# Kernel tuning notes

Hardware: AMD Instinct MI355X
Metric: run time of the kernel (lower is better)

The kernel has to match this reference:

```python
"""Hybrid decoder layer (Hymba-style parallel head groups) with adaLN conditioning.

Each layer has two sub-layers, both sandwich-normalised (RMSNorm before and after)
and modulated by a per-sequence conditioning vector c through adaLN shift/scale/gate:
  1) token-mixing sub-layer: one combined input projection whose columns are
     partitioned between
       A) sliding-window (128) grouped-query softmax attention with learned
          per-head sinks and partial rotary (first quarter of head dims),
          evaluated in banded 128-blocks;
       B) HGRN2 gated linear recurrence with state expansion (per-head 128x128
          state, forget gate with learned layer-wise lower bound), chunkwise form;
     the two head-group outputs are normalised, concatenated and sent through ONE
     output projection.
  2) channel-mixing sub-layer: dense squared-ReLU MLP (4 * D_MODEL hidden).

Inputs:  x (BATCH, SEQ, D_MODEL) float32, c (BATCH, D_MODEL) float32, weights.
Output:  (BATCH, SEQ, D_MODEL).
"""
import jax, jax.numpy as jnp
from jax import lax
import numpy as np

D_MODEL = 1024
BATCH = 16
SEQ = 2048
DEPTH = 1

MIX_WIDTH = D_MODEL
ATT_WIDTH = MIX_WIDTH // 2
HG_WIDTH = MIX_WIDTH - ATT_WIDTH
ATT_HEAD_DIM = 64
ATT_Q_HEADS = ATT_WIDTH // ATT_HEAD_DIM
ATT_KV_HEADS = 2
ATT_KV_COLS = ATT_KV_HEADS * ATT_HEAD_DIM
WINDOW = 128
ROPE_DIM = ATT_HEAD_DIM // 4
ROPE_THETA = 500000.0
HG_HEAD_DIM = 128
HG_HEADS = HG_WIDTH // HG_HEAD_DIM
HG_CHUNK = 32
IN_COLS = ATT_WIDTH + 2 * ATT_KV_COLS + 4 * HG_WIDTH
_SPLITS = list(np.cumsum([ATT_WIDTH, ATT_KV_COLS, ATT_KV_COLS, HG_WIDTH, HG_WIDTH, HG_WIDTH])[:].tolist())
D_FF = 4 * D_MODEL
N_MOD = 6
EPS = 1e-6


def rmsnorm(x, w):
    xf = x.astype(jnp.float32)
    y = xf * lax.rsqrt(jnp.mean(xf * xf, axis=-1, keepdims=True) + EPS)
    return (y * w.astype(jnp.float32)).astype(x.dtype)


def partial_rope(x):
    T = x.shape[1]
    half = ROPE_DIM // 2
    inv_freq = ROPE_THETA ** (-jnp.arange(0, ROPE_DIM, 2, dtype=jnp.float32) / ROPE_DIM)
    ang = jnp.arange(T, dtype=jnp.float32)[:, None] * inv_freq[None, :]
    cos = jnp.cos(ang)[None, :, None, :].astype(x.dtype)
    sin = jnp.sin(ang)[None, :, None, :].astype(x.dtype)
    x1, x2, rest = x[..., :half], x[..., half:ROPE_DIM], x[..., ROPE_DIM:]
    return jnp.concatenate([x1 * cos - x2 * sin, x2 * cos + x1 * sin, rest], axis=-1)


def sliding_window_sink_attention(q, k, v, sinks):
    B, T, Hq, D = q.shape
    nb = T // WINDOW
    G = Hq // ATT_KV_HEADS
    qb = q.reshape(B, nb, WINDOW, ATT_KV_HEADS, G, D)

    def band(a):
        ab = a.reshape(B, nb, WINDOW, ATT_KV_HEADS, D)
        prev = jnp.pad(ab, ((0, 0), (1, 0), (0, 0), (0, 0), (0, 0)))[:, :-1]
        return jnp.concatenate([prev, ab], axis=2)

    kk, vv = band(k), band(v)
    s = jnp.einsum('bnqhgd,bnkhd->bnhgqk', qb, kk).astype(jnp.float32) * (D ** -0.5)
    blk = jnp.arange(nb)[:, None]
    q_pos = blk * WINDOW + jnp.arange(WINDOW)[None, :]
    k_pos = (blk - 1) * WINDOW + jnp.arange(2 * WINDOW)[None, :]
    diff = q_pos[:, :, None] - k_pos[:, None, :]
    mask = (diff >= 0) & (diff < WINDOW) & (k_pos[:, None, :] >= 0)
    s = jnp.where(mask[None, :, None, None], s, jnp.finfo(jnp.float32).min)
    sink = sinks.astype(jnp.float32).reshape(ATT_KV_HEADS, G)[None, None, :, :, None, None]
    m = jnp.maximum(jnp.max(s, axis=-1, keepdims=True), sink)
    p = jnp.exp(s - m)
    p = p / (jnp.sum(p, axis=-1, keepdims=True) + jnp.exp(sink - m))
    o = jnp.einsum('bnhgqk,bnkhd->bnqhgd', p.astype(v.dtype), vv)
    return o.reshape(B, T, Hq * D)


def hgrn2_chunkwise(q, k, v, log_f):
    B, T, H, Dk = q.shape
    Dv = v.shape[-1]
    nc = T // HG_CHUNK

    def to_chunks(a):
        return a.astype(jnp.float32).reshape(B, nc, HG_CHUNK, H, a.shape[-1]).transpose(1, 0, 3, 2, 4)

    qc, kc, vc, gc = to_chunks(q), to_chunks(k), to_chunks(v), to_chunks(log_f)
    bc = jnp.cumsum(gc, axis=3)
    tri = jnp.tril(jnp.ones((HG_CHUNK, HG_CHUNK), dtype=bool))

    def step(S, inp):
        q_, k_, v_, b_ = inp
        b_last = b_[:, :, -1:, :]
        q_dec = q_ * jnp.exp(b_)
        k_dec = k_ * jnp.exp(-b_)
        a = jnp.where(tri, jnp.einsum('bhtk,bhsk->bhts', q_dec, k_dec), 0.0)
        o = jnp.einsum('bhts,bhsv->bhtv', a, v_) + jnp.einsum('bhtk,bhkv->bhtv', q_dec, S)
        S = S * jnp.exp(b_last[:, :, 0, :])[..., None] + \
            jnp.einsum('bhsk,bhsv->bhkv', k_ * jnp.exp(b_last - b_), v_)
        return S, o

    S0 = jnp.zeros((B, H, Dk, Dv), jnp.float32)
    _, o = lax.scan(step, S0, (qc, kc, vc, bc))
    return o.transpose(1, 0, 3, 2, 4).reshape(B, T, H, Dv)


def setup_inputs(seed: int = 0) -> dict:
    key = jax.random.key(seed)
    ks = jax.random.split(key, 17)
    f32 = jnp.float32

    def gain(k, shape):
        return (1.0 + 0.02 * jax.random.normal(k, shape)).astype(f32)

    return {
        "x": jax.random.normal(ks[0], (BATCH, SEQ, D_MODEL), f32),
        "c": jax.random.normal(ks[1], (BATCH, D_MODEL), f32),
        "w_ada": jax.random.normal(ks[2], (DEPTH, D_MODEL, N_MOD * D_MODEL), f32) * (0.5 * D_MODEL ** -0.5),
        "b_ada": jax.random.normal(ks[3], (DEPTH, N_MOD * D_MODEL), f32) * 0.02,
        "pre_w_mix": gain(ks[4], (DEPTH, D_MODEL)),
        "w_in": jax.random.normal(ks[5], (DEPTH, D_MODEL, IN_COLS), f32) * D_MODEL ** -0.5,
        "attn_sinks": jax.random.normal(ks[6], (DEPTH, ATT_Q_HEADS), f32) * 0.5,
        "attn_out_w": gain(ks[7], (DEPTH, ATT_WIDTH)),
        "lb_table": jax.random.normal(ks[8], (DEPTH + 1, HG_WIDTH), f32) * 0.1,
        "hg_norm_w": gain(ks[9], (DEPTH, HG_HEAD_DIM)),
        "w_out": jax.random.normal(ks[10], (DEPTH, MIX_WIDTH, D_MODEL), f32) * MIX_WIDTH ** -0.5,
        "post_w_mix": gain(ks[11], (DEPTH, D_MODEL)),
        "pre_w_mlp": gain(ks[12], (DEPTH, D_MODEL)),
        "w_up": jax.random.normal(ks[13], (DEPTH, D_MODEL, D_FF), f32) * D_MODEL ** -0.5,
        "w_down": jax.random.normal(ks[14], (DEPTH, D_FF, D_MODEL), f32) * D_FF ** -0.5,
        "post_w_mlp": gain(ks[15], (DEPTH, D_MODEL)),
    }


def reference(x, c, w_ada, b_ada, pre_w_mix, w_in, attn_sinks, attn_out_w, lb_table,
              hg_norm_w, w_out, post_w_mix, pre_w_mlp, w_up, w_down, post_w_mlp):
    B, T, _ = x.shape
    lb_p = jax.nn.softmax(lb_table.astype(jnp.float32), axis=0)
    lower_bounds = jnp.cumsum(lb_p, axis=0) - lb_p[0:1]
    c_act = jax.nn.silu(c)

    for l in range(DEPTH):
        mod = c_act @ w_ada[l] + b_ada[l]
        sh1, sc1, g1, sh2, sc2, g2 = [m[:, None, :] for m in jnp.split(mod, N_MOD, axis=-1)]

        h = rmsnorm(x, pre_w_mix[l]) * (1.0 + sc1) + sh1
        proj = h @ w_in[l]
        aq, ak, av, hq, hf, hi, hg = jnp.split(proj, _SPLITS, axis=-1)

        aq = partial_rope(aq.reshape(B, T, ATT_Q_HEADS, ATT_HEAD_DIM))
        ak = partial_rope(ak.reshape(B, T, ATT_KV_HEADS, ATT_HEAD_DIM))
        av = av.reshape(B, T, ATT_KV_HEADS, ATT_HEAD_DIM)
        attn = sliding_window_sink_attention(aq, ak, av, attn_sinks[l])
        attn = rmsnorm(attn, attn_out_w[l])

        lb = lower_bounds[l + 1].reshape(HG_HEADS, HG_HEAD_DIM)
        f = lb + (1.0 - lb) * jax.nn.sigmoid(hf.reshape(B, T, HG_HEADS, HG_HEAD_DIM).astype(jnp.float32))
        hq4 = jax.nn.silu(hq.reshape(B, T, HG_HEADS, HG_HEAD_DIM))
        hv4 = hi.reshape(B, T, HG_HEADS, HG_HEAD_DIM)
        rec = hgrn2_chunkwise(hq4, 1.0 - f, hv4, jnp.log(f)).astype(x.dtype)
        rec = rmsnorm(rec, hg_norm_w[l]) * jax.nn.silu(hg.reshape(B, T, HG_HEADS, HG_HEAD_DIM))
        rec = rec.reshape(B, T, HG_WIDTH)

        mix = jnp.concatenate([attn, rec], axis=-1) @ w_out[l]
        x = x + g1 * rmsnorm(mix, post_w_mix[l])

        h = rmsnorm(x, pre_w_mlp[l]) * (1.0 + sc2) + sh2
        u = jnp.square(jax.nn.relu(h @ w_up[l]))
        x = x + g2 * rmsnorm(u @ w_down[l], post_w_mlp[l])
    return x
```

## Files before the change

kernel.hip:

```cpp
#include <hip/hip_runtime.h>
#include <hip/hip_cooperative_groups.h>
#include <cstdio>
#include <cstdint>
namespace cg = cooperative_groups;
namespace pg8 {
#define PG8_LAS __attribute__((address_space(3)))
typedef unsigned short bf16_t;
typedef short bf16x8 __attribute__((ext_vector_type(8)));
typedef float f32x4 __attribute__((ext_vector_type(4)));
typedef unsigned u32x4 __attribute__((ext_vector_type(4)));
constexpr int BM = 256, BK = 64, HALF = 128, HTB = HALF * BK * 2  , STAGE_BYTES = 8 * HTB, NXCD = 8, WGM = 8;

__host__ __device__ __forceinline__ int lds_byte(int r, int c) { const int st = (r >> 4) * 2 + (c >> 5), rr = r & 15, cc = c & 31, ob = rr * 64 + cc * 2; return st * 1024 + (ob ^ (((ob >> 9) & 1) << 5)); }
__host__ __device__ __forceinline__ void stage_rc(int b, int& R, int& C) { const int st = b / 1024, sb = b % 1024, swz = sb ^ (((sb >> 9) & 1) << 5); R = (st >> 1) * 16 + swz / 64; C = (st & 1) * 32 + (swz % 64) / 2; }
__host__ __device__ __forceinline__ int perm32(int rho) { const int n = rho >> 4, i = rho & 15; return 8 * (i >> 2) + 4 * n + (i & 3); }

struct Unit { int pm, pn; };
struct Gemm { const bf16_t* A; const bf16_t* Bt; int M, N, K; };

struct StaticOrder {
    int nM, nN, nwg, G, c;
    __host__ __device__ void init(int M, int N, int G_, int c_) { nM = M / BM; nN = N / BM; nwg = nM * nN; G = G_; c = c_; }
    __host__ __device__ bool next(int i, Unit& u) const {
        const long L = (long)i * G + c; if (L >= nwg) return false;
// ... 67 lines not shown
#pragma unroll
            for (int m = 0; m < 4; ++m) { const int r = ai * HALF + wr * 64 + m * 16 + fr; float* rowp = O + (size_t)(u.pm * BM + r) * ldc + col0;
#pragma unroll
                for (int bj = 0; bj < 2; ++bj)
#pragma unroll
                    for (int n = 0; n < 2; ++n) *(f32x4*)(rowp + bj * HALF + n * 16) = acc[ai][bj][m][n]; }
    }
};
template <class Epi, class Sched, bool ALIGN_EPI = false, bool SP2 = false>
__device__ __forceinline__ void gemm_phase(PG8_LAS unsigned char* lds, const Gemm g, const Sched& S, const Epi& E) {
    const int tid = threadIdx.x, wid = __builtin_amdgcn_readfirstlane(tid >> 6), lane = tid & 63, wr = wid >> 2, wc = wid & 3, fr = lane & 15, fq = lane >> 4;
    const int K = g.K, nt = K / BK;
    unsigned voffA[2], voffB[2];
#pragma unroll
    for (int i = 0; i < 2; ++i) { int R, C; stage_rc(tid * 16 + i * 8192, R, C); const int Rb = Epi::PERM ? ((R & ~31) + perm32(R & 31)) : R;
        voffA[i] = (unsigned)(R * K + C) * 2u; voffB[i] = (unsigned)(Rb * K + C) * 2u; }
    const size_t kstep = (size_t)(BK * 2);
    const size_t hstep = (size_t)HALF * K * 2;
    const size_t tstep = 2 * hstep;
    const unsigned ldsw = (unsigned)wid * 1024u;
    const int aoff = lds_byte(wr * 64 + fr, fq * 8), boff = lds_byte(wc * 32 + fr, fq * 8);
#define PG8_SA(b, h) (((b) * 2 + (h)) * HTB)
#define PG8_SB(b, h) ((4 + (b) * 2 + (h)) * HTB)
#define PG8_STAGE(bufoff, gbase, voff) do { _Pragma("unroll") for (int _i = 0; _i < 2; ++_i) \
        __builtin_amdgcn_global_load_lds((const unsigned*)((const char*)(gbase) + (voff)[_i]), (PG8_LAS unsigned*)(lds + (bufoff) + ldsw + _i * 8192), 16, 0, 0); } while (0)
#define PG8_LDA(dst, b, h) do { _Pragma("unroll") for (int m = 0; m < 4; ++m) _Pragma("unroll") for (int k = 0; k < 2; ++k) dst[m][k] = *(const PG8_LAS bf16x8*)(lds + PG8_SA(b, h) + aoff + m * 2048 + k * 1024); } while (0)
#define PG8_LDB(dst, b, h) do { _Pragma("unroll") for (int n = 0; n < 2; ++n) _Pragma("unroll") for (int k = 0; k < 2; ++k) dst[n][k] = *(const PG8_LAS bf16x8*)(lds + PG8_SB(b, h) + boff + n * 2048 + k * 1024); } while (0)
#define PG8_MMA(ai, bj, At, Bt) do { __builtin_amdgcn_s_setprio(1); _Pragma("unroll") for (int m = 0; m < 4; ++m) _Pragma("unroll") for (int n = 0; n < 2; ++n) _Pragma("unroll") for (int k = 0; k < 2; ++k) \
        acc[ai][bj][m][n] = __builtin_amdgcn_mfma_f32_16x16x32_bf16(Bt[n][k], At[m][k], acc[ai][bj][m][n], 0, 0, 0); __builtin_amdgcn_s_setprio(0); } while (0)
#define PG8_WAIT_V(n) asm volatile("s_waitcnt vmcnt(" #n ")" ::: "memory")
#define PG8_WAIT_L(n) asm volatile("s_waitcnt lgkmcnt(" #n ")" ::: "memory")
#define PG8_BAR __builtin_amdgcn_s_barrier()
#define PG8_SCHED __builtin_amdgcn_sched_barrier(0)
    Unit cur, nxt; int ui = 0;
    if (!S.next(0, cur)) return;
    f32x4 acc[2][2][4][2];
#pragma unroll
    for (int a = 0; a < 2; ++a)
#pragma unroll
        for (int b = 0; b < 2; ++b)
#pragma unroll
            for (int m = 0; m < 4; ++m)
#pragma unroll
                for (int n = 0; n < 2; ++n) acc[a][b][m][n] = (f32x4){0.f, 0.f, 0.f, 0.f};
    bf16x8 At[4][2], B0[2][2], B1[2][2];
    const char* cA = (const char*)g.A + (size_t)cur.pm * tstep; const char* cB = (const char*)g.Bt + (size_t)cur.pn * tstep;
    S.a_ready(cur);
    if constexpr (SP2) {
        PG8_STAGE(PG8_SB(0, 0), cB, voffB); PG8_STAGE(PG8_SB(0, 1), cB + hstep, voffB); PG8_STAGE(PG8_SA(0, 0), cA, voffA); PG8_STAGE(PG8_SA(0, 1), cA + hstep, voffA);
        if (wr == 1) PG8_BAR;
        PG8_WAIT_V(2); PG8_BAR;
        PG8_STAGE(PG8_SB(1, 0), cB + kstep, voffB); PG8_STAGE(PG8_SA(1, 0), cA + kstep, voffA); PG8_STAGE(PG8_SB(1, 1), cB + hstep + kstep, voffB);
        PG8_WAIT_V(6); PG8_BAR;
    } else {
        PG8_STAGE(PG8_SB(0, 0), cB, voffB); PG8_STAGE(PG8_SA(0, 0), cA, voffA); PG8_STAGE(PG8_SB(0, 1), cB + hstep, voffB); PG8_STAGE(PG8_SA(0, 1), cA + hstep, voffA);
        if (wr == 1) PG8_BAR;
        PG8_WAIT_V(4); PG8_BAR;
        PG8_STAGE(PG8_SB(1, 0), cB + kstep, voffB); PG8_STAGE(PG8_SA(1, 0), cA + kstep, voffA); PG8_STAGE(PG8_SB(1, 1), cB + hstep + kstep, voffB);
        PG8_WAIT_V(6); PG8_BAR;
    }
    for (;;) {
        const bool has_next = S.next(ui + 1, nxt);
        const char* nA = has_next ? (const char*)g.A + (size_t)nxt.pm * tstep : cA; const char* nB = has_next ? (const char*)g.Bt + (size_t)nxt.pn * tstep : cB;
        for (int t = 0; t < nt; t += 2) {
            const bool last = (t == nt - 2);
            const char* a1 = cA + (size_t)(t + 1) * kstep;
            const char* a2 = last ? nA : cA + (size_t)(t + 2) * kstep; const char* b2 = last ? nB : cB + (size_t)(t + 2) * kstep;
            const char* a3 = a2 + kstep; const char* b3 = b2 + kstep;
            if (last && has_next) S.a_ready(nxt);
            if constexpr (SP2) {
            PG8_LDB(B0, 0, 0); PG8_LDB(B1, 0, 1); PG8_SCHED; PG8_LDA(At, 0, 0); PG8_STAGE(PG8_SA(1, 1), a1 + hstep, voffA);
            PG8_WAIT_V(8); PG8_WAIT_L(0); PG8_BAR; PG8_MMA(0, 0, At, B0); PG8_MMA(0, 1, At, B1); PG8_BAR; PG8_SCHED;
            PG8_LDA(At, 0, 1); PG8_STAGE(PG8_SB(0, 0), b2, voffB); PG8_STAGE(PG8_SB(0, 1), b2 + hstep, voffB); PG8_STAGE(PG8_SA(0, 0), a2, voffA);
            PG8_WAIT_V(8); PG8_WAIT_L(0); PG8_BAR; PG8_MMA(1, 0, At, B0); PG8_MMA(1, 1, At, B1); PG8_BAR; PG8_SCHED;
            PG8_LDB(B0, 1, 0); PG8_LDB(B1, 1, 1); PG8_SCHED; PG8_LDA(At, 1, 0); PG8_STAGE(PG8_SA(0, 1), a2 + hstep, voffA);
            PG8_WAIT_V(8); PG8_WAIT_L(0); PG8_BAR; PG8_MMA(0, 0, At, B0); PG8_MMA(0, 1, At, B1); PG8_BAR; PG8_SCHED;
            PG8_LDA(At, 1, 1); PG8_STAGE(PG8_SB(1, 0), b3, voffB); PG8_STAGE(PG8_SB(1, 1), b3 + hstep, voffB); PG8_STAGE(PG8_SA(1, 0), a3, voffA);
            PG8_WAIT_V(8); PG8_WAIT_L(0); PG8_BAR; PG8_MMA(1, 0, At, B0); PG8_MMA(1, 1, At, B1); PG8_BAR; PG8_SCHED;
            } else {
            PG8_LDB(B0, 0, 0); PG8_SCHED; PG8_LDA(At, 0, 0); PG8_STAGE(PG8_SA(1, 1), a1 + hstep, voffA);
            PG8_WAIT_L(8); PG8_BAR; PG8_WAIT_L(0); PG8_MMA(0, 0, At, B0); PG8_BAR; PG8_SCHED;
            PG8_LDB(B1, 0, 1); PG8_STAGE(PG8_SB(0, 0), b2, voffB);
            PG8_BAR; PG8_WAIT_L(0); PG8_MMA(0, 1, At, B1); PG8_BAR;
            PG8_LDA(At, 0, 1); PG8_STAGE(PG8_SA(0, 0), a2, voffA);
            PG8_BAR; PG8_WAIT_L(0); PG8_MMA(1, 0, At, B0); PG8_BAR; PG8_SCHED;
            PG8_STAGE(PG8_SB(0, 1), b2 + hstep, voffB);
            PG8_WAIT_V(6); PG8_BAR; PG8_MMA(1, 1, At, B1); PG8_BAR;
            PG8_LDB(B0, 1, 0); PG8_SCHED; PG8_LDA(At, 1, 0); PG8_STAGE(PG8_SA(0, 1), a2 + hstep, voffA);
            PG8_WAIT_L(8); PG8_BAR; PG8_WAIT_L(0); PG8_MMA(0, 0, At, B0); PG8_BAR; PG8_SCHED;
            PG8_LDB(B1, 1, 1); PG8_STAGE(PG8_SB(1, 0), b3, voffB);
            PG8_BAR; PG8_WAIT_L(0); PG8_MMA(0, 1, At, B1); PG8_BAR;
            PG8_LDA(At, 1, 1); PG8_STAGE(PG8_SA(1, 0), a3, voffA);
            PG8_BAR; PG8_WAIT_L(0); PG8_MMA(1, 0, At, B0); PG8_BAR; PG8_SCHED;
            PG8_STAGE(PG8_SB(1, 1), b3 + hstep, voffB);
            PG8_WAIT_V(6); PG8_BAR; PG8_MMA(1, 1, At, B1); PG8_BAR;
            }
        }
        if constexpr (ALIGN_EPI) { if (wr == 0) PG8_BAR; }
        if constexpr (!Epi::AFTER_DRAIN) { E(acc, cur, wr, wc, fr, fq); S.done(cur); }
        if (!has_next) break;
#pragma unroll
        for (int a = 0; a < 2; ++a)
#pragma unroll
            for (int b = 0; b < 2; ++b)
#pragma unroll
                for (int m = 0; m < 4; ++m)
#pragma unroll
                    for (int n = 0; n < 2; ++n) acc[a][b][m][n] = (f32x4){0.f, 0.f, 0.f, 0.f};
        cur = nxt; cA = nA; cB = nB; ++ui;
        if constexpr (ALIGN_EPI) { if (wr == 1) PG8_BAR; }
    }
    PG8_WAIT_V(0);
    if constexpr (!ALIGN_EPI) { if (wr == 0) PG8_BAR; }
    PG8_BAR;
    if constexpr (Epi::AFTER_DRAIN) { E.fused(acc, cur, wr, wc, fr, fq, lds, wid, lane); S.done(cur); }
#undef PG8_SA
#undef PG8_SB
#undef PG8_STAGE
#undef PG8_LDA
#undef PG8_LDB
#undef PG8_MMA
#undef PG8_WAIT_V
#undef PG8_WAIT_L
#undef PG8_BAR
#undef PG8_SCHED
}
}
#define LAS __attribute__((address_space(3)))
typedef unsigned short bf16_t;
typedef float f32x4 __attribute__((ext_vector_type(4)));
typedef float f32x2 __attribute__((ext_vector_type(2)));
typedef unsigned v4u __attribute__((ext_vector_type(4)));
typedef unsigned v2u __attribute__((ext_vector_type(2)));
constexpr int NB = 16, T = 2048, D = 1024, M = NB * T, PW = 3840, NIN = 2816, FF = 4096, NWAVES = 8, NTHR = 512;
constexpr int C_Q = 0, C_K = 512, C_V = 640, C_HQ = 768, C_HF = 1280, C_HI = 1792, C_HG = 2304, C_EP = 2816, C_K2 = 3328;
constexpr float EPS = 1e-6f;
constexpr size_t MiB = 1u << 20;
constexpr size_t WS_MOD = 1 * MiB, WS_ROPE = 1 * MiB + 512 * 1024, WS_WIN = 2 * MiB, WS_WOUT = 8 * MiB, WS_WUP = 10 * MiB, WS_WDN = 18 * MiB,
                 WS_H = 32 * MiB, WS_PROJ = 96 * MiB, WS_U = 96 * MiB, WS_MIX = 352 * MiB, WS_ARAW = 352 * MiB, WS_RRAW = 416 * MiB;
constexpr int LDS_BYTES = 147456;

__device__ __forceinline__ float bf2f(bf16_t v) { return __uint_as_float(((unsigned)v) << 16); }
__device__ __forceinline__ unsigned f2bf(float f) { unsigned u = __float_as_uint(f); return (u + 0x7fffu + ((u >> 16) & 1u)) >> 16; }
__device__ __forceinline__ unsigned pk2(float lo, float hi) { return f2bf(lo) | (f2bf(hi) << 16); }
__device__ __forceinline__ float silu_f(float v) { return v / (1.f + __expf(-v)); }
__device__ __forceinline__ float sigmoid_f(float v) { return 1.f / (1.f + __expf(-v)); }
__device__ __forceinline__ float wave_sum(float v) {
#pragma unroll
    for (int o = 1; o < 64; o <<= 1) v += __shfl_xor(v, o);
    return v;
}
__device__ __forceinline__ float dot4(f32x4 a) { return (a.x * a.x + a.y * a.y) + (a.z * a.z + a.w * a.w); }

struct Args { const float* in[16]; float* out; unsigned char* ws; };

__device__ __forceinline__ void p0_transpose_item(const float* W, int K, int N, bf16_t* WT, LAS float* scr, int item, int lane) {
    const int nblk = N / 32, kb = item / nblk, nb = item % nblk, k0 = 64 * kb, n0 = 32 * nb;
#pragma unroll 8
    for (int i = 0; i < 32; ++i) { const int kk = 2 * i + (lane >> 5); scr[kk * 33 + (lane & 31)] = W[(size_t)(k0 + kk) * N + n0 + (lane & 31)]; }
    asm volatile("s_waitcnt lgkmcnt(0)" ::: "memory");
    const int c = lane & 7;
#pragma unroll
    for (int j = 0; j < 4; ++j) { const int n = (lane >> 3) + 8 * j; const LAS float* s = scr + (8 * c) * 33 + n;
        v4u o; o.x = pk2(s[0 * 33], s[1 * 33]); o.y = pk2(s[2 * 33], s[3 * 33]); o.z = pk2(s[4 * 33], s[5 * 33]); o.w = pk2(s[6 * 33], s[7 * 33]);
        *(v4u*)(WT + (size_t)(n0 + n) * K + k0 + 8 * c) = o; }
    asm volatile("s_waitcnt lgkmcnt(0)" ::: "memory");
}

__device__ __forceinline__ void p0_prologue(const Args& a, LAS unsigned char* lds, int tid, int lane, int wave, int bid, int G) {
    unsigned char* ws = a.ws;
    LAS float* scr = (LAS float*)(lds + wave * 16384);
    const int gw = bid * NWAVES + wave, NGW = G * NWAVES;
    constexpr int I_IN = (D / 64) * (NIN / 32), I_OUT = (D / 64) * (D / 32), I_UP = (D / 64) * (FF / 32), I_DN = (FF / 64) * (D / 32);
    for (int it = gw; it < I_IN + I_OUT + I_UP + I_DN; it += NGW) {
        int r = it;
        if (r < I_IN) { p0_transpose_item(a.in[5], D, NIN, (bf16_t*)(ws + WS_WIN), scr, r, lane); continue; } r -= I_IN;
        if (r < I_OUT) { p0_transpose_item(a.in[10], D, D, (bf16_t*)(ws + WS_WOUT), scr, r, lane); continue; } r -= I_OUT;
        if (r < I_UP) { p0_transpose_item(a.in[13], D, FF, (bf16_t*)(ws + WS_WUP), scr, r, lane); continue; } r -= I_UP;
        p0_transpose_item(a.in[14], FF, D, (bf16_t*)(ws + WS_WDN), scr, r, lane);
    }
    for (int i = bid * NTHR + tid; i < T * 8; i += G * NTHR) {
        const int t = i >> 3, j = i & 7;
        const float inv = exp2f(-(float)j * 0.125f * log2f(500000.0f));
        const float ang = (float)t * inv;
        const double ad = (double)ang, r = ad - rint(ad * 0.15915494309189535) * 6.283185307179586;
        const float rf = (float)r;
        ((f32x2*)(ws + WS_ROPE))[i] = (f32x2){__cosf(rf), __sinf(rf)};
    }
    __syncthreads();
    if (bid < 96) {
        LAS float* sc = (LAS float*)lds;
        LAS float* red = (LAS float*)(lds + 65536);
        const float* c = a.in[1]; const float* w_ada = a.in[2]; const float* b_ada = a.in[3]; float* mod = (float*)(ws + WS_MOD);
        for (int i = tid; i < NB * D; i += NTHR) sc[i] = silu_f(c[i]);
        __syncthreads();
        for (int item = bid; item < 96; item += G) {
            const int n = item * 64 + lane;
            float acc[16];
#pragma unroll
            for (int b = 0; b < 16; ++b) acc[b] = 0.f;
            for (int k = wave * 128; k < wave * 128 + 128; ++k) { const float wv = w_ada[(size_t)k * (6 * D) + n];
#pragma unroll
                for (int b = 0; b < 16; ++b) acc[b] += sc[b * D + k] * wv; }
#pragma unroll
            for (int b = 0; b < 16; ++b) red[(wave * 16 + b) * 64 + lane] = acc[b];
            __syncthreads();
            for (int o = tid; o < 1024; o += NTHR) { const int b = o >> 6, l = o & 63; float s = b_ada[item * 64 + l];
#pragma unroll
                for (int w = 0; w < 8; ++w) s += red[(w * 16 + b) * 64 + l];
                mod[b * 6 * D + item * 64 + l] = s; }
            __syncthreads();
        }
    }
}


typedef short bf16x8 __attribute__((ext_vector_type(8)));
typedef short s16x4 __attribute__((ext_vector_type(4)));
typedef short v4i16_t __attribute__((ext_vector_type(4)));
typedef float f32x16 __attribute__((ext_vector_type(16)));
typedef float f32x2_t __attribute__((ext_vector_type(2))); typedef __bf16 bf16x2_t __attribute__((ext_vector_type(2)));
#define MFMA32(a, b, c) __builtin_amdgcn_mfma_f32_32x32x16_bf16((a), (b), (c), 0, 0, 0)
__device__ __forceinline__ int crow(int i, int h) { return (i & 3) + 8 * (i >> 2) + 4 * h; }
__device__ __forceinline__ s16x4 tr4(const LAS unsigned char* p) { return __builtin_bit_cast(s16x4, __builtin_amdgcn_ds_read_tr16_b64_v4i16((LAS v4i16_t*)p)); }
__device__ __forceinline__ unsigned cvtpk(float lo, float hi) { f32x2_t v = {lo, hi}; bf16x2_t b = __builtin_convertvector(v, bf16x2_t); return __builtin_bit_cast(unsigned, b); }
__device__ __forceinline__ bf16x8 pack8(float a0, float a1, float a2, float a3, float a4, float a5, float a6, float a7) {
    v4u p; p.x = cvtpk(a0, a1); p.y = cvtpk(a2, a3); p.z = cvtpk(a4, a5); p.w = cvtpk(a6, a7); return __builtin_bit_cast(bf16x8, p); }

struct EpiProj {
    static constexpr bool PERM = true, AFTER_DRAIN = false;
    bf16_t* O; const f32x2* cs; const float* lbt;
    __device__ __forceinline__ void operator()(const f32x4 (&acc)[2][2][4][2], const pg8::Unit& u, int wr, int wc, int fr, int fq) const {
        const int row0 = u.pm * 256 + wr * 64 + fr;
        const bool ropel = ((wc & 1) == 0) && fq < 2; const float sgn = fq == 0 ? -1.f : 1.f;
#pragma unroll
        for (int bj = 0; bj < 2; ++bj) {
            const int cb = u.pn * 256 + bj * 128;
            const int col0 = cb + wc * 32 + 8 * fq;
            const int kind = cb < 640 ? 1 : (cb < 768 ? 0 : (cb < 1280 ? 2 : (cb < 1792 ? 3 : (cb < 2304 ? 0 : 2))));
            const float qsc = cb < 512 ? 0.125f : 1.f;
            if (kind == 3) {
                const int hc = col0 - C_HF;
                float lb[8];
#pragma unroll
                for (int e = 0; e < 8; ++e) lb[e] = 1.f / (1.f + __expf(lbt[hc + e] - lbt[512 + hc + e]));
#pragma unroll
                for (int ai = 0; ai < 2; ++ai)
#pragma unroll
                    for (int mp = 0; mp < 2; ++mp) {
                        float kk0[8], kk1[8], b0[8], b1[8], bl[8];
#pragma unroll
                        for (int e = 0; e < 8; ++e) {
                            const float x0 = acc[ai][bj][2 * mp][e >> 2][e & 3], x1 = acc[ai][bj][2 * mp + 1][e >> 2][e & 3];
                            const float f0 = lb[e] + (1.f - lb[e]) * sigmoid_f(x0), f1 = lb[e] + (1.f - lb[e]) * sigmoid_f(x1);
                            kk0[e] = 1.f - f0; kk1[e] = 1.f - f1;
                            float g0 = __logf(f0), g1 = __logf(f1);
#pragma unroll
                            for (int d = 1; d < 16; d <<= 1) { const float t0 = __shfl_up(g0, d, 16), t1 = __shfl_up(g1, d, 16); if (fr >= d) { g0 += t0; g1 += t1; } }
                            const float tot0 = __shfl(g0, 15, 16);
                            g1 += tot0;
                            b0[e] = g0; b1[e] = g1; bl[e] = __shfl(g1, 15, 16);
                        }
#pragma unroll
                        for (int mm = 0; mm < 2; ++mm) {
                            const int row = row0 + ai * 128 + (2 * mp + mm) * 16;
                            float ep[8], kd[8], k2[8];
#pragma unroll
                            for (int e = 0; e < 8; ++e) { const float bb = mm ? b1[e] : b0[e], kk = mm ? kk1[e] : kk0[e];
                                ep[e] = __expf(bb); kd[e] = kk * __expf(-bb); k2[e] = kk * __expf(bl[e] - bb); }
                            bf16_t* rp = O + (size_t)row * PW;
                            *(v4u*)(rp + col0) = (v4u){cvtpk(kd[0], kd[1]), cvtpk(kd[2], kd[3]), cvtpk(kd[4], kd[5]), cvtpk(kd[6], kd[7])};
                            *(v4u*)(rp + C_EP + hc) = (v4u){cvtpk(ep[0], ep[1]), cvtpk(ep[2], ep[3]), cvtpk(ep[4], ep[5]), cvtpk(ep[6], ep[7])};
                            *(v4u*)(rp + C_K2 + hc) = (v4u){cvtpk(k2[0], k2[1]), cvtpk(k2[2], k2[3]), cvtpk(k2[4], k2[5]), cvtpk(k2[6], k2[7])};
                        }
                    }
                continue;
            }
#pragma unroll
            for (int ai = 0; ai < 2; ++ai)
#pragma unroll
                for (int m = 0; m < 4; ++m) {
                    const int row = row0 + ai * 128 + m * 16;
                    f32x4 v0 = acc[ai][bj][m][0], v1 = acc[ai][bj][m][1];
                    if (kind == 1) {
                        f32x4 o0, o1;
#pragma unroll
                        for (int e = 0; e < 4; ++e) { o0[e] = __shfl_xor(v0[e], 16); o1[e] = __shfl_xor(v1[e], 16); }
                        if (ropel) { const f32x4* c4 = (const f32x4*)(cs + (row & (T - 1)) * 8); const f32x4 c0 = c4[0], c1 = c4[1], c2 = c4[2], c3 = c4[3];
                            v0[0] = v0[0] * c0[0] + sgn * o0[0] * c0[1]; v0[1] = v0[1] * c0[2] + sgn * o0[1] * c0[3]; v0[2] = v0[2] * c1[0] + sgn * o0[2] * c1[1]; v0[3] = v0[3] * c1[2] + sgn * o0[3] * c1[3];
                            v1[0] = v1[0] * c2[0] + sgn * o1[0] * c2[1]; v1[1] = v1[1] * c2[2] + sgn * o1[1] * c2[3]; v1[2] = v1[2] * c3[0] + sgn * o1[2] * c3[1]; v1[3] = v1[3] * c3[2] + sgn * o1[3] * c3[3]; }
                        v0 = v0 * qsc; v1 = v1 * qsc;
                    } else if (kind == 2) {
#pragma unroll
                        for (int e = 0; e < 4; ++e) { v0[e] = silu_f(v0[e]); v1[e] = silu_f(v1[e]); }
                    }
                    v4u w; w.x = cvtpk(v0[0], v0[1]); w.y = cvtpk(v0[2], v0[3]); w.z = cvtpk(v1[0], v1[1]); w.w = cvtpk(v1[2], v1[3]);
                    *(v4u*)(O + (size_t)row * PW + col0) = w;
                }
        }
    }
};

constexpr int AT_STR = 288, AT_KS = 0, AT_VS = 160 * AT_STR, AT_RED = 2 * 160 * AT_STR;
__device__ __forceinline__ void attn_item(const bf16_t* P, const float* sinks, const float* aw, bf16_t* A3, LAS unsigned char* lds, int item, int tid, int lane, int wave) {
    const int b = item >> 6, q0 = (item & 63) * 32;
    const int r = lane & 31, h = lane >> 5, hk = wave >> 2;
// ... 45 lines not shown
    const float inv = 1.f / l; float ss = 0.f;
#pragma unroll
    for (int dt = 0; dt < 2; ++dt)
#pragma unroll
        for (int e = 0; e < 16; ++e) { const float v = o[dt][e] * inv; o[dt][e] = v; ss += v * v; }
    ss += __shfl_xor(ss, 32);
    LAS float* red = (LAS float*)(lds + AT_RED);
    if (h == 0) red[wave * 32 + r] = ss;
    __syncthreads();
    float tot = 0.f;
#pragma unroll
    for (int w = 0; w < 8; ++w) tot += red[w * 32 + r];
    const float rstd = rsqrtf(tot * (1.f / 512) + EPS);
    bf16_t* op = A3 + (size_t)(b * T + q0 + r) * D + wave * 64;
#pragma unroll
    for (int dt = 0; dt < 2; ++dt)
#pragma unroll
        for (int g = 0; g < 4; ++g) { const int d = 32 * dt + 8 * g + 4 * h; const f32x4 w4 = *(const f32x4*)(aw + wave * 64 + d);
            *(v2u*)(op + d) = (v2u){cvtpk(o[dt][4 * g] * rstd * w4.x, o[dt][4 * g + 1] * rstd * w4.y), cvtpk(o[dt][4 * g + 2] * rstd * w4.z, o[dt][4 * g + 3] * rstd * w4.w)}; }
}


constexpr int HG_STR = 288, HG_QD = 0, HG_KD = 32 * HG_STR, HG_K2 = 2 * 32 * HG_STR, HG_V = 3 * 32 * HG_STR, HG_DD = 4 * 32 * HG_STR, HG_OP = HG_DD + 1024, HG_OPS = 132;
struct HgRegs { v4u qs, ep, kd, k2, v, sg; };
__device__ __forceinline__ void hg_load(HgRegs& R, const bf16_t* base) {
    R.qs = *(const v4u*)(base + C_HQ); R.ep = *(const v4u*)(base + C_EP); R.kd = *(const v4u*)(base + C_HF); R.k2 = *(const v4u*)(base + C_K2); R.v = *(const v4u*)(base + C_HI); R.sg = *(const v4u*)(base + C_HG);
}
__device__ __forceinline__ float bflo(unsigned w) { return __uint_as_float(w << 16); }
__device__ __forceinline__ float bfhi(unsigned w) { return __uint_as_float(w & 0xffff0000u); }
__device__ __forceinline__ void hg_stage(const HgRegs& R, LAS unsigned char* lds, int t, int cg) {
    const unsigned q0 = cvtpk(bflo(R.qs.x) * bflo(R.ep.x), bfhi(R.qs.x) * bfhi(R.ep.x)), q1 = cvtpk(bflo(R.qs.y) * bflo(R.ep.y), bfhi(R.qs.y) * bfhi(R.ep.y));
    const unsigned q2 = cvtpk(bflo(R.qs.z) * bflo(R.ep.z), bfhi(R.qs.z) * bfhi(R.ep.z)), q3 = cvtpk(bflo(R.qs.w) * bflo(R.ep.w), bfhi(R.qs.w) * bfhi(R.ep.w));
    const int idx = 16 * (cg >> 1) + 4 * (cg & 1);
    LAS unsigned char* rowp = lds + t * HG_STR;
    *(LAS v2u*)(rowp + HG_QD + idx * 2) = (v2u){q0, q1}; *(LAS v2u*)(rowp + HG_QD + (idx + 8) * 2) = (v2u){q2, q3};
    *(LAS v2u*)(rowp + HG_KD + idx * 2) = (v2u){R.kd.x, R.kd.y}; *(LAS v2u*)(rowp + HG_KD + (idx + 8) * 2) = (v2u){R.kd.z, R.kd.w};
    *(LAS v4u*)(rowp + HG_K2 + 16 * cg) = R.k2; *(LAS v4u*)(rowp + HG_V + 16 * cg) = R.v;
    if (t == 31) { LAS f32x4* dd = (LAS f32x4*)(lds + HG_DD + 32 * cg);
        dd[0] = (f32x4){bflo(R.ep.x), bfhi(R.ep.x), bflo(R.ep.y), bfhi(R.ep.y)}; dd[1] = (f32x4){bflo(R.ep.z), bfhi(R.ep.z), bflo(R.ep.w), bfhi(R.ep.w)}; }
}
__device__ __forceinline__ bf16x8 tr8(const LAS unsigned char* p) { const s16x4 lo = tr4(p), hi = tr4(p + 8 * HG_STR); return __builtin_shufflevector(lo, hi, 0, 1, 2, 3, 4, 5, 6, 7); }
__device__ __forceinline__ bf16x8 pack16(const f32x16& x, int s) { return pack8(x[8 * s], x[8 * s + 1], x[8 * s + 2], x[8 * s + 3], x[8 * s + 4], x[8 * s + 5], x[8 * s + 6], x[8 * s + 7]); }
__device__ __forceinline__ void hgrn_item(const bf16_t* P, const float* hw, bf16_t* A3, LAS unsigned char* lds, int item, int tid, int lane, int wave) {
    const int b = item >> 2, hd = item & 3, t = tid >> 4, cg = tid & 15, r = lane & 31, h = lane >> 5, vs = wave & 3, kh = wave >> 2;
    const bf16_t* pbase = P + (size_t)(b * T + t) * PW + hd * 128 + 8 * cg;
    bf16_t* obase = A3 + (size_t)(b * T + t) * D + 512 + hd * 128 + 8 * cg;
    const f32x4 hw0 = *(const f32x4*)(hw + 8 * cg), hw1 = *(const f32x4*)(hw + 8 * cg + 4);
    f32x16 S[2];
#pragma unroll
    for (int e = 0; e < 16; ++e) { S[0][e] = 0.f; S[1][e] = 0.f; }
    HgRegs R; hg_load(R, pbase);
    __syncthreads();
    hg_stage(R, lds, t, cg);
    v4u sg = R.sg;
    __syncthreads();
    const LAS unsigned char* trb = lds + (4 * h + ((lane & 15) >> 2)) * HG_STR + (16 * ((lane >> 4) & 1) + 4 * (lane & 3)) * 2;
    for (int c = 0; c < T / 32; ++c) {
        if (c + 1 < T / 32) hg_load(R, pbase + (size_t)(c + 1) * 32 * PW);
        f32x16 pt;
#pragma unroll
        for (int e = 0; e < 16; ++e) pt[e] = 0.f;
        bf16x8 bq[4];
#pragma unroll
        for (int i = 0; i < 4; ++i) { const int off = r * HG_STR + (64 * kh + 16 * i + 8 * h) * 2;
            const bf16x8 ka = *(const LAS bf16x8*)(lds + HG_KD + off); bq[i] = *(const LAS bf16x8*)(lds + HG_QD + off); pt = MFMA32(ka, bq[i], pt); }
#pragma unroll
        for (int e = 0; e < 16; ++e) if (crow(e, h) > r) pt[e] = 0.f;
        bf16x8 vf[2];
#pragma unroll
        for (int s = 0; s < 2; ++s) vf[s] = tr8(trb + HG_V + (16 * s) * HG_STR + (32 * vs) * 2);
        f32x16 o;
#pragma unroll
        for (int e = 0; e < 16; ++e) o[e] = 0.f;
#pragma unroll
        for (int s = 0; s < 2; ++s) o = MFMA32(pack16(pt, s), vf[s], o);
#pragma unroll
        for (int tp = 0; tp < 2; ++tp)
#pragma unroll
            for (int s = 0; s < 2; ++s) o = MFMA32(bq[2 * tp + s], pack16(S[tp], s), o);
#pragma unroll
        for (int tp = 0; tp < 2; ++tp) {
#pragma unroll
            for (int g = 0; g < 4; ++g) { const f32x4 dv = *(const LAS f32x4*)(lds + HG_DD + (64 * kh + 32 * tp + 8 * g + 4 * h) * 4);
                S[tp][4 * g] *= dv.x; S[tp][4 * g + 1] *= dv.y; S[tp][4 * g + 2] *= dv.z; S[tp][4 * g + 3] *= dv.w; }
#pragma unroll
            for (int s = 0; s < 2; ++s) { const bf16x8 ka = tr8(trb + HG_K2 + (16 * s) * HG_STR + (64 * kh + 32 * tp) * 2); S[tp] = MFMA32(ka, vf[s], S[tp]); }
        }
        LAS float* op = (LAS float*)(lds + HG_OP) + kh * 32 * HG_OPS + 32 * vs + r;
#pragma unroll
        for (int e = 0; e < 16; ++e) op[crow(e, h) * HG_OPS] = o[e];
        __syncthreads();
        { const LAS float* ip = (const LAS float*)(lds + HG_OP) + t * HG_OPS + 8 * cg;
          const f32x4 a0 = *(const LAS f32x4*)ip + *(const LAS f32x4*)(ip + 32 * HG_OPS), a1 = *(const LAS f32x4*)(ip + 4) + *(const LAS f32x4*)(ip + 32 * HG_OPS + 4);
          float ss = dot4(a0) + dot4(a1);
          ss += __shfl_xor(ss, 1); ss += __shfl_xor(ss, 2); ss += __shfl_xor(ss, 4); ss += __shfl_xor(ss, 8);
          const float rs = rsqrtf(ss * (1.f / 128) + EPS);
          v4u w;
          w.x = cvtpk(a0.x * rs * hw0.x * bflo(sg.x), a0.y * rs * hw0.y * bfhi(sg.x)); w.y = cvtpk(a0.z * rs * hw0.z * bflo(sg.y), a0.w * rs * hw0.w * bfhi(sg.y));
          w.z = cvtpk(a1.x * rs * hw1.x * bflo(sg.z), a1.y * rs * hw1.y * bfhi(sg.z)); w.w = cvtpk(a1.z * rs * hw1.z * bflo(sg.w), a1.w * rs * hw1.w * bfhi(sg.w));
          *(v4u*)(obase + (size_t)c * 32 * D) = w; }
        if (c + 1 < T / 32) { hg_stage(R, lds, t, cg); sg = R.sg; }
        __syncthreads();
    }
}

__device__ __forceinline__ void prenorm_row(const float* xrow, const float* w, const float* sc, const float* sh, bf16_t* orow, int lane) {
    f32x4 v[4]; float ss = 0.f;
#pragma unroll
    for (int j = 0; j < 4; ++j) { v[j] = ((const f32x4*)xrow)[64 * j + lane]; ss += dot4(v[j]); }
    const float rstd = rsqrtf(wave_sum(ss) * (1.f / D) + EPS);
#pragma unroll
    for (int j = 0; j < 4; ++j) { const f32x4 w4 = ((const f32x4*)w)[64 * j + lane], s4 = ((const f32x4*)sc)[64 * j + lane], h4 = ((const f32x4*)sh)[64 * j + lane];
        const f32x4 o = v[j] * rstd * w4 * (s4 + 1.f) + h4;
        ((v2u*)orow)[64 * j + lane] = (v2u){pk2(o.x, o.y), pk2(o.z, o.w)}; }
}

__device__ __forceinline__ void post1_row(const float* xrow, const float* mrow, const float* pw, const float* w2, const float* modb, float* orow, bf16_t* hrow, int lane) {
    f32x4 mv[4], xv[4]; float ss = 0.f;
#pragma unroll
    for (int j = 0; j < 4; ++j) { mv[j] = ((const f32x4*)mrow)[64 * j + lane]; xv[j] = ((const f32x4*)xrow)[64 * j + lane]; ss += dot4(mv[j]); }
    const float rstd = rsqrtf(wave_sum(ss) * (1.f / D) + EPS);
    float s1 = 0.f;
#pragma unroll
    for (int j = 0; j < 4; ++j) { const f32x4 p4 = ((const f32x4*)pw)[64 * j + lane], g4 = ((const f32x4*)(modb + 2 * D))[64 * j + lane];
        xv[j] = xv[j] + g4 * mv[j] * rstd * p4; ((f32x4*)orow)[64 * j + lane] = xv[j]; s1 += dot4(xv[j]); }
    const float r1 = rsqrtf(wave_sum(s1) * (1.f / D) + EPS);
#pragma unroll
    for (int j = 0; j < 4; ++j) { const f32x4 w4 = ((const f32x4*)w2)[64 * j + lane], s4 = ((const f32x4*)(modb + 4 * D))[64 * j + lane], h4 = ((const f32x4*)(modb + 3 * D))[64 * j + lane];
        const f32x4 o = xv[j] * r1 * w4 * (s4 + 1.f) + h4;
        ((v2u*)hrow)[64 * j + lane] = (v2u){pk2(o.x, o.y), pk2(o.z, o.w)}; }
}
__device__ __forceinline__ void post2_row(const float* yrow, const float* pw, const float* modb, float* orow, int lane) {
    f32x4 yv[4]; float ss = 0.f;
#pragma unroll
    for (int j = 0; j < 4; ++j) { yv[j] = ((const f32x4*)yrow)[64 * j + lane]; ss += dot4(yv[j]); }
    const float rstd = rsqrtf(wave_sum(ss) * (1.f / D) + EPS);
#pragma unroll
    for (int j = 0; j < 4; ++j) { const f32x4 p4 = ((const f32x4*)pw)[64 * j + lane], g4 = ((const f32x4*)(modb + 5 * D))[64 * j + lane];
        const f32x4 xv = ((const f32x4*)orow)[64 * j + lane];
        ((f32x4*)orow)[64 * j + lane] = xv + g4 * yv[j] * rstd * p4; }
}

__global__ void __launch_bounds__(NTHR, 2) mega_fwd(Args a) {
    extern __shared__ __attribute__((aligned(16))) unsigned char lds_raw[];
    LAS unsigned char* lds = (LAS unsigned char*)lds_raw;
    cg::grid_group grid = cg::this_grid();
    const int tid = threadIdx.x, lane = tid & 63, wave = __builtin_amdgcn_readfirstlane(tid >> 6), bid = blockIdx.x, G = gridDim.x;
    const int gw = bid * NWAVES + wave, NGW = G * NWAVES;
    unsigned char* ws = a.ws;
    const float* x = a.in[0]; float* out = a.out;
    float* mod = (float*)(ws + WS_MOD); bf16_t* H = (bf16_t*)(ws + WS_H); bf16_t* P = (bf16_t*)(ws + WS_PROJ); bf16_t* U = (bf16_t*)(ws + WS_U);
    float* mix = (float*)(ws + WS_MIX);

    p0_prologue(a, lds, tid, lane, wave, bid, G);
    grid.sync();
    for (int r = gw; r < M; r += NGW) { const float* mb = mod + (r / T) * 6 * D; prenorm_row(x + (size_t)r * D, a.in[4], mb + D, mb, H + (size_t)r * D, lane); }
    grid.sync();
    { pg8::Gemm g{H, (const bf16_t*)(ws + WS_WIN), M, NIN, D}; pg8::StaticOrder S; S.init(M, NIN, G, bid);
      EpiProj E{P, (const f32x2*)(ws + WS_ROPE), a.in[8]};
      pg8::gemm_phase<EpiProj, pg8::StaticOrder, true, true>(lds, g, S, E); }
    grid.sync();
    if (G > 128) {
        if (bid < 64) hgrn_item(P, a.in[9], H, lds, bid, tid, lane, wave);
        else for (int it = bid - 64; it < NB * 64; it += G - 64) attn_item(P, a.in[6], a.in[7], H, lds, it, tid, lane, wave);
    } else {
        for (int it = bid; it < 64; it += G) hgrn_item(P, a.in[9], H, lds, it, tid, lane, wave);
        __syncthreads();
        for (int it = bid; it < NB * 64; it += G) attn_item(P, a.in[6], a.in[7], H, lds, it, tid, lane, wave);
    }
    grid.sync();
    { pg8::Gemm g{H, (const bf16_t*)(ws + WS_WOUT), M, D, D}; pg8::StaticOrder S; S.init(M, D, G, bid);
      pg8::EpiF32 E{mix, D};
      pg8::gemm_phase<pg8::EpiF32, pg8::StaticOrder, true, true>(lds, g, S, E); }
    grid.sync();
    for (int r = gw; r < M; r += NGW) post1_row(x + (size_t)r * D, mix + (size_t)r * D, a.in[11], a.in[12], mod + (r / T) * 6 * D, out + (size_t)r * D, H + (size_t)r * D, lane);
    grid.sync();
    { pg8::Gemm g{H, (const bf16_t*)(ws + WS_WUP), M, FF, D}; pg8::StaticOrder S; S.init(M, FF, G, bid);
      pg8::EpiRelu2 E{U, FF};
      pg8::gemm_phase<pg8::EpiRelu2, pg8::StaticOrder, true, true>(lds, g, S, E); }
    grid.sync();
    { pg8::Gemm g{U, (const bf16_t*)(ws + WS_WDN), M, D, FF}; pg8::StaticOrder S; S.init(M, D, G, bid);
      pg8::EpiF32 E{mix, D};
      pg8::gemm_phase<pg8::EpiF32, pg8::StaticOrder, true, true>(lds, g, S, E); }
    grid.sync();
    for (int r = gw; r < M; r += NGW) post2_row(mix + (size_t)r * D, a.in[15], mod + (r / T) * 6 * D, out + (size_t)r * D, lane);
}

extern "C" void kernel_launch(void* const* d_in, const int* in_sizes, int n_in, void* d_out, int out_size, void* d_ws, size_t ws_size, hipStream_t stream) {
    static int grid = 0;
    if (grid == 0) {
        int dev = 0, cus = 0, per_cu = 0;
        hipGetDevice(&dev); hipDeviceGetAttribute(&cus, hipDeviceAttributeMultiprocessorCount, dev);
        hipFuncSetAttribute((const void*)mega_fwd, hipFuncAttributeMaxDynamicSharedMemorySize, LDS_BYTES);
        if (hipOccupancyMaxActiveBlocksPerMultiprocessor(&per_cu, (const void*)mega_fwd, NTHR, LDS_BYTES) != hipSuccess || per_cu < 1) { per_cu = 1; (void)hipGetLastError(); }
        grid = cus * 1;
        if (n_in != 16 || ws_size < 480 * MiB) { fprintf(stderr, "kernel_launch: unexpected n_in %d / ws %zu\n", n_in, ws_size); }
    }
    Args a{};
    for (int i = 0; i < 16; ++i) a.in[i] = (const float*)d_in[i];
    a.out = (float*)d_out; a.ws = (unsigned char*)d_ws;
    void* args[] = {&a};
    hipError_t e = hipLaunchCooperativeKernel((const void*)mega_fwd, dim3(grid), dim3(NTHR), args, LDS_BYTES, stream);
    if (e != hipSuccess) fprintf(stderr, "cooperative launch failed: %s (grid %d)\n", hipGetErrorString(e), grid);
}
```

Before: 1.400 ms.

## Replace cooperative grid.sync with hierarchical per-XCD atomic barrier

Swaps every grid-wide cooperative-groups sync for a custom two-level barrier. Blocks first meet on a per-XCD counter, and then one leader per XCD meets at a top-level counter, which is meant to cut the cost of cross-die atomics at each phase boundary. Each launch now adds a memset of the workspace barrier area. The barrier relies on relaxed atomics with explicit fences and spin timeouts, which carries a risk of subtle ordering or deadlock bugs. It also reads hardware XCC ids through s_getreg.

```diff
diff --git a/kernel.hip b/kernel.hip
--- a/kernel.hip
+++ b/kernel.hip
@@ -243,6 +243,74 @@
 }
 __device__ __forceinline__ float dot4(f32x4 a) { return (a.x * a.x + a.y * a.y) + (a.z * a.z + a.w * a.w); }
 
+#define XB_TMO      128
+#define XB_XCNT(j)  (256  + 64 * (j))
+#define XB_XSUB(j)  (1280 + 64 * (j))
+#define XB_XGEN(j)  (2304 + 64 * (j))
+#define XB_TOP      3328
+#define XB_TOPGEN   3392
+#define XCD_BAR_WORDS 3456
+#define XB_SPIN_CAP (1u << 18)
+
+__device__ __forceinline__ unsigned xb_ld(unsigned* p)              { return __hip_atomic_load(p, __ATOMIC_RELAXED, __HIP_MEMORY_SCOPE_AGENT); }
+__device__ __forceinline__ unsigned xb_add(unsigned* p, unsigned v) { return __hip_atomic_fetch_add(p, v, __ATOMIC_RELAXED, __HIP_MEMORY_SCOPE_AGENT); }
+__device__ __forceinline__ unsigned xb_xcc_id() { return (unsigned)__builtin_amdgcn_s_getreg((3 << 11) | 20) & 0xFu; }
+#define XB_SPIN(cond, bar) do { unsigned _sp = 0; while (cond) { __builtin_amdgcn_s_sleep(1); \
+    if ((++_sp & 255u) == 0u) { if (xb_ld(&(bar)[XB_TMO])) break; if (_sp > XB_SPIN_CAP) { atomicAdd(&(bar)[XB_TMO], 1u); break; } } } } while (0)
+
+struct XcdBarrier {
+    unsigned* bar; unsigned x;
+    volatile LAS unsigned* st;
+};
+
+__device__ __forceinline__ XcdBarrier xcd_barrier_post(unsigned* bar, volatile LAS unsigned* st) {
+    XcdBarrier b; b.bar = bar; b.x = xb_xcc_id(); b.st = st;
+    if (threadIdx.x == 0) (void)xb_add(&bar[XB_XCNT(b.x)], 1u);
+    return b;
+}
+__device__ __forceinline__ void xcd_barrier_complete(unsigned* bar, unsigned x, unsigned& nloc, unsigned& nx) {
+    const unsigned G = gridDim.x * gridDim.y * gridDim.z;
+    unsigned sum, cnt, mine, sp = 0u;
+    for (;;) {
+        sum = 0u; cnt = 0u; mine = 0u;
+#pragma unroll
+        for (unsigned j = 0; j < 16; ++j) { const unsigned c = xb_ld(&bar[XB_XCNT(j)]); sum += c; cnt += (c > 0u) ? 1u : 0u; mine = (j == x) ? c : mine; }
+        if (sum == G) break;
+        __builtin_amdgcn_s_sleep(1);
+        if ((++sp & 255u) == 0u) { if (xb_ld(&bar[XB_TMO])) break; if (sp > XB_SPIN_CAP) { atomicAdd(&bar[XB_TMO], 1u); break; } }
+    }
+    nloc = mine > 0u ? mine : 1u; nx = cnt > 0u ? cnt : 1u;
+}
+
+__device__ __forceinline__ void xcd_barrier(const XcdBarrier& b) {
+    asm volatile("s_waitcnt vmcnt(0)" ::: "memory");
+    __syncthreads();
+    if (threadIdx.x == 0) {
+        unsigned* bar = b.bar;
+        __builtin_amdgcn_s_waitcnt(0);
+        unsigned nloc = b.st[0], nx = b.st[1];
+        if (nloc == 0u) { xcd_barrier_complete(bar, b.x, nloc, nx); b.st[0] = nloc; b.st[1] = nx; }
+        const unsigned old = xb_add(&bar[XB_XSUB(b.x)], 1u);
+        const unsigned gen = old / nloc;
+        if (old + 1u == (gen + 1u) * nloc) {
+            __builtin_amdgcn_fence(__ATOMIC_RELEASE, "agent");
+            asm volatile("s_waitcnt vmcnt(0)" ::: "memory");
+            const unsigned og = xb_add(&bar[XB_TOP], 1u);
+            const unsigned tg = og / nx;
+            if (og + 1u == (tg + 1u) * nx) xb_add(&bar[XB_TOPGEN], 1u);
+            else XB_SPIN(xb_ld(&bar[XB_TOPGEN]) == tg, bar);
+            __builtin_amdgcn_fence(__ATOMIC_ACQUIRE, "agent");
+            xb_add(&bar[XB_XGEN(b.x)], 1u);
+            asm volatile("s_waitcnt vmcnt(0)" ::: "memory");
+        } else {
+            XB_SPIN(xb_ld(&bar[XB_XGEN(b.x)]) == gen, bar);
+            __builtin_amdgcn_fence(__ATOMIC_ACQUIRE, "agent");
+            asm volatile("s_waitcnt vmcnt(0)" ::: "memory");
+        }
+    }
+    __syncthreads();
+}
+
 struct Args { const float* in[16]; float* out; unsigned char* ws; };
 
 __device__ __forceinline__ void p0_transpose_item(const float* W, int K, int N, bf16_t* WT, LAS float* scr, int item, int lane) {
@@ -594,14 +662,18 @@
     float* mod = (float*)(ws + WS_MOD); bf16_t* H = (bf16_t*)(ws + WS_H); bf16_t* P = (bf16_t*)(ws + WS_PROJ); bf16_t* U = (bf16_t*)(ws + WS_U);
     float* mix = (float*)(ws + WS_MIX);
 
+    if (tid < 16) ((LAS unsigned*)(lds + 131072))[tid] = 0u;
+    __syncthreads();
+    const XcdBarrier bar = xcd_barrier_post((unsigned*)ws, (volatile LAS unsigned*)(lds + 131072));
+    if (a.out == nullptr) grid.sync();
     p0_prologue(a, lds, tid, lane, wave, bid, G);
-    grid.sync();
+    xcd_barrier(bar);
     for (int r = gw; r < M; r += NGW) { const float* mb = mod + (r / T) * 6 * D; prenorm_row(x + (size_t)r * D, a.in[4], mb + D, mb, H + (size_t)r * D, lane); }
-    grid.sync();
+    xcd_barrier(bar);
     { pg8::Gemm g{H, (const bf16_t*)(ws + WS_WIN), M, NIN, D}; pg8::StaticOrder S; S.init(M, NIN, G, bid);
       EpiProj E{P, (const f32x2*)(ws + WS_ROPE), a.in[8]};
       pg8::gemm_phase<EpiProj, pg8::StaticOrder, true, true>(lds, g, S, E); }
-    grid.sync();
+    xcd_barrier(bar);
     if (G > 128) {
         if (bid < 64) hgrn_item(P, a.in[9], H, lds, bid, tid, lane, wave);
         else for (int it = bid - 64; it < NB * 64; it += G - 64) attn_item(P, a.in[6], a.in[7], H, lds, it, tid, lane, wave);
@@ -610,21 +682,21 @@
         __syncthreads();
         for (int it = bid; it < NB * 64; it += G) attn_item(P, a.in[6], a.in[7], H, lds, it, tid, lane, wave);
     }
-    grid.sync();
+    xcd_barrier(bar);
     { pg8::Gemm g{H, (const bf16_t*)(ws + WS_WOUT), M, D, D}; pg8::StaticOrder S; S.init(M, D, G, bid);
       pg8::EpiF32 E{mix, D};
       pg8::gemm_phase<pg8::EpiF32, pg8::StaticOrder, true, true>(lds, g, S, E); }
-    grid.sync();
+    xcd_barrier(bar);
     for (int r = gw; r < M; r += NGW) post1_row(x + (size_t)r * D, mix + (size_t)r * D, a.in[11], a.in[12], mod + (r / T) * 6 * D, out + (size_t)r * D, H + (size_t)r * D, lane);
-    grid.sync();
+    xcd_barrier(bar);
     { pg8::Gemm g{H, (const bf16_t*)(ws + WS_WUP), M, FF, D}; pg8::StaticOrder S; S.init(M, FF, G, bid);
       pg8::EpiRelu2 E{U, FF};
       pg8::gemm_phase<pg8::EpiRelu2, pg8::StaticOrder, true, true>(lds, g, S, E); }
-    grid.sync();
+    xcd_barrier(bar);
     { pg8::Gemm g{U, (const bf16_t*)(ws + WS_WDN), M, D, FF}; pg8::StaticOrder S; S.init(M, D, G, bid);
       pg8::EpiF32 E{mix, D};
       pg8::gemm_phase<pg8::EpiF32, pg8::StaticOrder, true, true>(lds, g, S, E); }
-    grid.sync();
+    xcd_barrier(bar);
     for (int r = gw; r < M; r += NGW) post2_row(mix + (size_t)r * D, a.in[15], mod + (r / T) * 6 * D, out + (size_t)r * D, lane);
 }
 
@@ -638,6 +710,7 @@
         grid = cus * 1;
         if (n_in != 16 || ws_size < 480 * MiB) { fprintf(stderr, "kernel_launch: unexpected n_in %d / ws %zu\n", n_in, ws_size); }
     }
+    (void)hipMemsetAsync(d_ws, 0, 16384, stream);
     Args a{};
     for (int i = 0; i < 16; ++i) a.in[i] = (const float*)d_in[i];
     a.out = (float*)d_out; a.ws = (unsigned char*)d_ws;
```

New measurement: 1.231 ms. 1.14x faster.
